# Kernel optimization log

Hardware: AMD Instinct MI355X
Metric: run time of the kernel (lower is better)

## Reference

```python
import math
import jax, jax.numpy as jnp
from jax import lax
import numpy as np

D_MODEL = 2048
BATCH = 8
SEQ = 2048
DEPTH = 4
DEC_BATCH = 32
DEC_SEQ = 64
PAST_LEN = 1024

CHUNK = 64
D_MIX = D_MODEL
A_HEADS = 4
A_HEAD_DIM = 128
A_WIDTH = A_HEADS * A_HEAD_DIM
IDX_HEADS = 16
IDX_DIM = 64
DSA_TOPK = 256
B_HEADS = 4
B_HEAD_DIM = 128
B_WIDTH = B_HEADS * B_HEAD_DIM
B_PREV_CHUNKS = 8
B_WIN = B_PREV_CHUNKS * CHUNK
REL_CLIP = 128
C_WIDTH = D_MIX - A_WIDTH - B_WIDTH
C_HEAD_DIM = 64
C_HEADS = C_WIDTH // C_HEAD_DIM
C_GROUPS = 4
C_STATE = 128
CONV_W = 4
CONV_DIM = C_WIDTH + 2 * C_GROUPS * C_STATE
D_FF = 4 * D_MODEL
ROPE_THETA = 500000.0
EPS = 1e-5

_COLS = (A_WIDTH, A_WIDTH, A_WIDTH, IDX_HEADS * IDX_DIM, IDX_DIM, IDX_HEADS,
         B_WIDTH, B_WIDTH, B_WIDTH,
         C_WIDTH, CONV_DIM, C_HEADS)
SPLIT_OFFSETS = tuple(int(v) for v in np.cumsum(_COLS)[:-1])
IN_COLS = int(sum(_COLS))


def rms_norm(x, w):
    x32 = x.astype(jnp.float32)
    y = x32 * lax.rsqrt(jnp.mean(x32 * x32, axis=-1, keepdims=True) + EPS)
    return y.astype(x.dtype) * w


def partial_rope(x, pos):
    d = x.shape[-1]
    rot = d // 4
    half = rot // 2
    inv = ROPE_THETA ** (-jnp.arange(half, dtype=jnp.float32) * 2.0 / rot)
    ang = pos.astype(jnp.float32)[:, None] * inv[None, :]
    cos = jnp.cos(ang)[None, :, None, :]
    sin = jnp.sin(ang)[None, :, None, :]
    x32 = x.astype(jnp.float32)
    x1, x2 = x32[..., :half], x32[..., half:rot]
    out = jnp.concatenate([x1 * cos - x2 * sin, x2 * cos + x1 * sin, x32[..., rot:]], axis=-1)
    return out.astype(x.dtype)


def dsa_select_attend(q, qi, wi, k, v, ki, limit, topk):
    S = k.shape[1]
    d = q.shape[-1]
    idx_logits = jnp.einsum('bqhd,bsd->bqhs', qi, ki).astype(jnp.float32) * IDX_DIM ** -0.5
    score = jnp.einsum('bqhs,bqh->bqs', jax.nn.relu(idx_logits), wi.astype(jnp.float32))
    admissible = jnp.arange(S) < limit
    score = jnp.where(admissible[None, None, :], score, -jnp.inf)
    _, sel = lax.top_k(score, topk)
    valid = sel < limit
    kg = jax.vmap(lambda kk, ii: kk[ii])(k, sel)
    vg = jax.vmap(lambda vv, ii: vv[ii])(v, sel)
    logits = jnp.einsum('bqhd,bqkhd->bhqk', q, kg).astype(jnp.float32) * d ** -0.5
    logits = jnp.where(valid[:, None, :, :], logits, -jnp.inf)
    p = jax.nn.softmax(logits, axis=-1).astype(v.dtype)
    return jnp.einsum('bhqk,bqkhd->bqhd', p, vg)


def dsa_prompt(q, qi, wi, k, v, ki):
    b, t = q.shape[:2]
    nc = t // CHUNK
    topk = min(DSA_TOPK, t // 4)

    def one_chunk(c):
        s0 = c * CHUNK
        sl = lambda a: lax.dynamic_slice_in_dim(a, s0, CHUNK, axis=1)
        return dsa_select_attend(sl(q), sl(qi), sl(wi), k, v, ki, s0 + CHUNK, topk)

    o = lax.map(one_chunk, jnp.arange(nc))
    return jnp.moveaxis(o, 0, 1).reshape(b, t, A_HEADS, A_HEAD_DIM)


def dsa_sample(q, qi, wi, k, v, ki):
    L = k.shape[1]
    topk = min(DSA_TOPK, L // 4)

    def one_seq(a):
        return dsa_select_attend(*[z[None] for z in a], L, topk)[0]

    return lax.map(one_seq, (q, qi, wi, k, v, ki))


def rel_bias(table, rel):
    return table[:, jnp.clip(rel, -REL_CLIP, REL_CLIP) + REL_CLIP]


def band_attn_prompt(q, k, v, table):
    b, t, h, d = q.shape
    nc = t // CHUNK
    nb = B_PREV_CHUNKS + 1
    qc = q.reshape(b, nc, CHUNK, h, d)
    pad = ((0, 0), (B_WIN, 0), (0, 0), (0, 0))
    kc = jnp.pad(k, pad).reshape(b, nc + B_PREV_CHUNKS, CHUNK, h, d)
    vc = jnp.pad(v, pad).reshape(b, nc + B_PREV_CHUNKS, CHUNK, h, d)
    band_idx = jnp.arange(nc)[:, None] + jnp.arange(nb)[None, :]
    kb = kc[:, band_idx].reshape(b, nc, nb * CHUNK, h, d)
    vb = vc[:, band_idx].reshape(b, nc, nb * CHUNK, h, d)
    j = jnp.arange(nb * CHUNK)
    rel = (B_WIN + jnp.arange(CHUNK))[:, None] - j[None, :]
    valid = (jnp.arange(nc)[:, None] * CHUNK - B_WIN + j[None, :]) >= 0
    logits = jnp.einsum('bcqhd,bckhd->bchqk', qc, kb).astype(jnp.float32) * d ** -0.5
    logits = logits + rel_bias(table, rel).astype(jnp.float32)[None, None]
    logits = jnp.where(valid[None, :, None, None, :], logits, -jnp.inf)
    p = jax.nn.softmax(logits, axis=-1).astype(v.dtype)
    o = jnp.einsum('bchqk,bckhd->bcqhd', p, vb)
    return o.reshape(b, t, h, d)


def band_attn_sample(q, k_new, v_new, k_buf, v_buf, table):
    t = q.shape[1]
    d = q.shape[-1]
    nbuf = k_buf.shape[1]
    k = jnp.concatenate([k_buf, k_new], axis=1)
    v = jnp.concatenate([v_buf, v_new], axis=1)
    rel = (nbuf + jnp.arange(t))[:, None] - jnp.arange(nbuf + t)[None, :]
    logits = jnp.einsum('bqhd,bkhd->bhqk', q, k).astype(jnp.float32) * d ** -0.5
    logits = logits + rel_bias(table, rel).astype(jnp.float32)[None]
    p = jax.nn.softmax(logits, axis=-1).astype(v.dtype)
    return jnp.einsum('bhqk,bkhd->bqhd', p, v)


def causal_dwconv(x, buf, w, bias):
    t = x.shape[1]
    xp = jnp.concatenate([buf, x], axis=1)
    y = bias + xp[:, 0:t] * w[0]
    for j in range(1, CONV_W):
        y = y + xp[:, j:j + t] * w[j]
    return y, xp[:, -(CONV_W - 1):]


def segsum(a):
    T = a.shape[-1]
    cs = jnp.cumsum(a, axis=-1)
    seg = cs[..., :, None] - cs[..., None, :]
    mask = jnp.tril(jnp.ones((T, T), dtype=bool))
    return jnp.where(mask, seg, -jnp.inf)


def ssd_scan(x, dt, a, bm, cm, h0, block):
    b, L, H, P = x.shape
    nc = L // block
    xd = (x * dt[..., None]).reshape(b, nc, block, H, P)
    ad = (dt * a).reshape(b, nc, block, H).transpose(0, 3, 1, 2)
    bm = bm.reshape(b, nc, block, H, -1)
    cm = cm.reshape(b, nc, block, H, -1)
    a_cs = jnp.cumsum(ad, axis=-1)
    decay_in = jnp.exp(segsum(ad))
    cb = jnp.einsum('bclhn,bcshn->bhcls', cm, bm)
    y_diag = jnp.einsum('bhcls,bcshp->bclhp', cb * decay_in, xd)
    decay_to_end = jnp.exp(a_cs[..., -1:] - a_cs)
    chunk_states = jnp.einsum('bclhn,bhcl,bclhp->bchpn', bm, decay_to_end, xd)
    states = jnp.concatenate([h0[:, None], chunk_states], axis=1)
    chunk_decay = jnp.exp(segsum(jnp.pad(a_cs[..., -1], ((0, 0), (0, 0), (1, 0)))))
    states = jnp.einsum('bhzc,bchpn->bzhpn', chunk_decay, states)
    h_in, h_last = states[:, :-1], states[:, -1]
    y_off = jnp.einsum('bclhn,bchpn,bhcl->bclhp', cm, h_in, jnp.exp(a_cs))
    return (y_diag + y_off).reshape(b, L, H, P), h_last


def ssd_mixer(z, xbc, dt_raw, conv_buf, h0, conv_w, conv_b, dt_bias, a_log, d_skip, gate_norm, block):
    f32 = jnp.float32
    b, t = z.shape[:2]
    xbc_c, new_buf = causal_dwconv(xbc, conv_buf, conv_w, conv_b)
    xbc_c = jax.nn.silu(xbc_c)
    xs, bs, cs = jnp.split(xbc_c, [C_WIDTH, C_WIDTH + C_GROUPS * C_STATE], axis=-1)
    rep = C_HEADS // C_GROUPS
    xs = xs.reshape(b, t, C_HEADS, C_HEAD_DIM).astype(f32)
    bs = jnp.repeat(bs.reshape(b, t, C_GROUPS, C_STATE).astype(f32), rep, axis=2)
    cs = jnp.repeat(cs.reshape(b, t, C_GROUPS, C_STATE).astype(f32), rep, axis=2)
    dt = jax.nn.softplus(dt_raw.astype(f32) + dt_bias.astype(f32))
    a = -jnp.exp(a_log.astype(f32))
    y, h_last = ssd_scan(xs, dt, a, bs, cs, h0.astype(f32), block)
    y = (y + d_skip.astype(f32)[:, None] * xs).reshape(b, t, C_WIDTH)
    g = (y * jax.nn.silu(z.astype(f32))).reshape(b, t, C_GROUPS, C_WIDTH // C_GROUPS)
    g = g * lax.rsqrt(jnp.mean(g * g, axis=-1, keepdims=True) + EPS)
    out = g.reshape(b, t, C_WIDTH).astype(z.dtype) * gate_norm
    return out, h_last.astype(z.dtype), new_buf


def trunk_layer(x, pos, lw, past):
    (norm1, w_in, w_out, b_rel, conv_w, conv_b, dt_bias, a_log, d_skip, gate_norm,
     norm2, w_up, w_down) = lw
    b, t, _ = x.shape
    h = rms_norm(x, norm1)
    proj = jnp.einsum('btd,de->bte', h, w_in)
    aq, ak, av, iq, ik, iw, bq, bk, bv, cz, cxbc, cdt = jnp.split(proj, SPLIT_OFFSETS, axis=-1)
    aq = partial_rope(aq.reshape(b, t, A_HEADS, A_HEAD_DIM), pos)
    ak = partial_rope(ak.reshape(b, t, A_HEADS, A_HEAD_DIM), pos)
    av = av.reshape(b, t, A_HEADS, A_HEAD_DIM)
    iq = partial_rope(iq.reshape(b, t, IDX_HEADS, IDX_DIM), pos)
    ik = partial_rope(ik.reshape(b, t, 1, IDX_DIM), pos)[:, :, 0]
    iw = iw * IDX_HEADS ** -0.5
    bq = bq.reshape(b, t, B_HEADS, B_HEAD_DIM)
    bk = bk.reshape(b, t, B_HEADS, B_HEAD_DIM)
    bv = bv.reshape(b, t, B_HEADS, B_HEAD_DIM)
    if past is None:
        o_a = dsa_prompt(aq, iq, iw, ak, av, ik)
        o_b = band_attn_prompt(bq, bk, bv, b_rel)
        conv_buf = jnp.zeros((b, CONV_W - 1, CONV_DIM), x.dtype)
        h0 = jnp.zeros((b, C_HEADS, C_HEAD_DIM, C_STATE), jnp.float32)
        block = CHUNK
        nkeep = min(B_WIN, t)
        b_k_rows, b_v_rows = bk[:, t - nkeep:], bv[:, t - nkeep:]
    else:
        pk, pv, pki, pbk, pbv, ph, pconv = past
        o_a = dsa_sample(aq, iq, iw,
                         jnp.concatenate([pk, ak], axis=1),
                         jnp.concatenate([pv, av], axis=1),
                         jnp.concatenate([pki, ik], axis=1))
        o_b = band_attn_sample(bq, bk, bv, pbk, pbv, b_rel)
        conv_buf, h0, block = pconv, ph, t
        b_k_rows, b_v_rows = bk, bv
    o_c, h_last, conv_new = ssd_mixer(cz, cxbc, cdt, conv_buf, h0, conv_w, conv_b,
                                      dt_bias, a_log, d_skip, gate_norm, block)
    mix = jnp.concatenate([o_a.reshape(b, t, A_WIDTH), o_b.reshape(b, t, B_WIDTH), o_c], axis=-1)
    x = x + jnp.einsum('bte,ed->btd', mix, w_out)
    u = jax.nn.relu(jnp.einsum('btd,df->btf', rms_norm(x, norm2), w_up))
    x = x + jnp.einsum('btf,fd->btd', jnp.square(u), w_down)
    return x, (ak, av, ik, b_k_rows, b_v_rows, h_last, conv_new)


def stack_states(states):
    return [jnp.stack([s[i] for s in states], axis=0) for i in range(7)]


def setup_inputs(seed: int = 0) -> dict:
    key = jax.random.key(seed)
    ks = jax.random.split(key, 24)
    f32 = jnp.float32
# ... rest of the reference not shown
```

## Files before the change

### kernel.hip

```cpp
#include <hip/hip_runtime.h>
#include <cstdio>
#include <cstdint>
#include <cstddef>
namespace pg8 {
#define PG8_LAS __attribute__((address_space(3)))
typedef unsigned short bf16_t;
typedef short bf16x8 __attribute__((ext_vector_type(8)));
typedef float f32x4 __attribute__((ext_vector_type(4)));
typedef unsigned u32x4 __attribute__((ext_vector_type(4)));
constexpr int BM = 256, BK = 64, HALF = 128, HTB = HALF * BK * 2  , STAGE_BYTES = 8 * HTB, NXCD = 8, WGM = 8;

__host__ __device__ __forceinline__ int lds_byte(int r, int c) { const int st = (r >> 4) * 2 + (c >> 5), rr = r & 15, cc = c & 31, ob = rr * 64 + cc * 2; return st * 1024 + (ob ^ (((ob >> 9) & 1) << 5)); }
__host__ __device__ __forceinline__ void stage_rc(int b, int& R, int& C) { const int st = b / 1024, sb = b % 1024, swz = sb ^ (((sb >> 9) & 1) << 5); R = (st >> 1) * 16 + swz / 64; C = (st & 1) * 32 + (swz % 64) / 2; }
__host__ __device__ __forceinline__ int perm32(int rho) { const int n = rho >> 4, i = rho & 15; return 8 * (i >> 2) + 4 * n + (i & 3); }

struct Unit { int pm, pn, kq; };
struct Gemm { const bf16_t* A; const bf16_t* Bt; int M, N, K, ld; };

struct StaticOrder {
    int nM, nN, nwg, G, c;
    __host__ __device__ void init(int M, int N, int G_, int c_) { nM = M / BM; nN = N / BM; nwg = nM * nN; G = G_; c = c_; }
    __host__ __device__ bool next(int i, Unit& u) const {
        const long L = (long)i * G + c; if (L >= nwg) return false;
        int wgid = (int)L; { const int q = nwg / NXCD, r = nwg % NXCD, xcd = wgid % NXCD, off = wgid / NXCD; wgid = (xcd < r ? xcd * (q + 1) : r * (q + 1) + (xcd - r) * q) + off; }
// ... 9 lines not shown
    __host__ __device__ void init(int pm0_, int npm_, int nN_, int nsplit_, int G_, int c_) { pm0 = pm0_; npm = npm_; nN = nN_; nsplit = nsplit_; G = G_; c = c_; }
    __host__ __device__ bool next(int i, Unit& u) const {
        const long L = (long)i * G + c; if (L >= (long)npm * nN * nsplit) return false;
        const int w = (int)L; u.kq = w % nsplit; u.pn = (w / nsplit) % nN; u.pm = pm0 + w / (nsplit * nN); return true;
    }
    __device__ __forceinline__ void a_ready(const Unit&) const {}
    __device__ __forceinline__ void done(const Unit&) const {}
};

typedef float f32x2_t __attribute__((ext_vector_type(2)));
typedef __bf16 bf16x2_t __attribute__((ext_vector_type(2)));
__device__ __forceinline__ unsigned cvt_pk_bf16(float lo, float hi) { f32x2_t v = {lo, hi}; bf16x2_t b = __builtin_convertvector(v, bf16x2_t); return __builtin_bit_cast(unsigned, b); }

template <int ACT  > struct EpiBf16 {
    static constexpr bool PERM = true, AFTER_DRAIN = false;
    bf16_t* O; int ldc;
    __device__ __forceinline__ void operator()(const f32x4 (&acc)[2][2][4][2], const Unit& u, int wr, int wc, int fr, int fq) const {
        const int row0 = u.pm * BM + wr * 64 + fr; const int col0 = u.pn * BM + wc * 32 + 8 * fq;
#pragma unroll
        for (int ai = 0; ai < 2; ++ai)
#pragma unroll
            for (int m = 0; m < 4; ++m) { bf16_t* rowp = O + (size_t)(row0 + ai * HALF + m * 16) * ldc + col0;
#pragma unroll
                for (int bj = 0; bj < 2; ++bj) { f32x4 v0 = acc[ai][bj][m][0], v1 = acc[ai][bj][m][1];
                    if (ACT == 1) {
#pragma unroll
                        for (int j = 0; j < 4; ++j) { const float a = v0[j] > 0.f ? v0[j] : 0.f, b = v1[j] > 0.f ? v1[j] : 0.f; v0[j] = a * a; v1[j] = b * b; } }
                    u32x4 w; w.x = cvt_pk_bf16(v0[0], v0[1]); w.y = cvt_pk_bf16(v0[2], v0[3]); w.z = cvt_pk_bf16(v1[0], v1[1]); w.w = cvt_pk_bf16(v1[2], v1[3]);
                    *(u32x4*)(rowp + bj * HALF) = w; } }
    }
};
struct EpiResF32 {
    static constexpr bool PERM = false, AFTER_DRAIN = false;
    float* X; int ldc;
    __device__ __forceinline__ void operator()(const f32x4 (&acc)[2][2][4][2], const Unit& u, int wr, int wc, int fr, int fq) const {
        const int row0 = u.pm * BM + wr * 64 + fr, col0 = u.pn * BM + wc * 32 + 4 * fq;
#pragma unroll
        for (int ai = 0; ai < 2; ++ai)
#pragma unroll
// ... 30 lines not shown
                    for (int bj = 0; bj < 2; ++bj)
#pragma unroll
                        for (int n = 0; n < 2; ++n) *(f32x4*)(rowp + bj * HALF + n * 16) = b[bj][n] + acc[ai][bj][m][n];
                    asm volatile("" ::: "memory"); }
        } else {
            float* base = P + (size_t)(u.kq - 1) * pstride;
#pragma unroll
            for (int ai = 0; ai < 2; ++ai)
#pragma unroll
                for (int m = 0; m < 4; ++m) { float* rowp = base + (size_t)(rowa - row0 + ai * HALF + m * 16) * ldc + col0;
#pragma unroll
                    for (int bj = 0; bj < 2; ++bj)
#pragma unroll
                        for (int n = 0; n < 2; ++n) *(f32x4*)(rowp + bj * HALF + n * 16) = acc[ai][bj][m][n]; }
        }
    }
};
template <class Epi, class Sched, bool ALIGN_EPI = false, bool SP2 = false>
__device__ __forceinline__ void gemm_phase(PG8_LAS unsigned char* lds, const Gemm g, const Sched& S, const Epi& E) {
    int tid_ = threadIdx.x; asm volatile("" : "+v"(tid_));
    const int tid = tid_, wid = __builtin_amdgcn_readfirstlane(tid >> 6), lane = tid & 63, wr = wid >> 2, wc = wid & 3, fr = lane & 15, fq = lane >> 4;
    const int K = g.K, nt = K / BK, ld = g.ld;
    unsigned voffA[2], voffB[2];
#pragma unroll
    for (int i = 0; i < 2; ++i) { int R, C; stage_rc(tid * 16 + i * 8192, R, C); const int Rb = Epi::PERM ? ((R & ~31) + perm32(R & 31)) : R;
        voffA[i] = (unsigned)(R * ld + C) * 2u; voffB[i] = (unsigned)(Rb * ld + C) * 2u; }
    const size_t kstep = (size_t)(BK * 2);
    const size_t hstep = (size_t)HALF * ld * 2;
    const size_t tstep = 2 * hstep;
    const unsigned ldsw = (unsigned)wid * 1024u;
// ... 142 lines not shown
constexpr size_t W_IN_B = (size_t)INP * DM * 2, W_OUT_B = (size_t)DM * DM * 2, W_UP_B = (size_t)DFF * DM * 2, W_DN_B = (size_t)DM * DFF * 2, W_LAYER_B = W_IN_B + W_OUT_B + W_UP_B + W_DN_B;
static_assert(W_LAYER_B == 101 * MiB, "weights per layer");
constexpr size_t WS_X = WS_W + DEPTH * W_LAYER_B;
constexpr size_t WS_H = WS_X + (size_t)NTOK * DM * 4;
constexpr size_t WS_MIX = WS_H + (size_t)NTOK * DM * 2;
constexpr size_t WS_PU = WS_MIX + (size_t)NTOK * DM * 2;
constexpr size_t WS_XBC = WS_PU + (size_t)NTOK * DFF * 2;
constexpr size_t WS_G = WS_XBC + (size_t)NTOK * 2048 * 2;
constexpr size_t WS_DTS = WS_G + (size_t)NTOK * 1024 * 4;
constexpr size_t WS_CAK = WS_DTS + 2 * MiB;
constexpr size_t WS_CAV = WS_CAK + (size_t)DBAT * PAST * 512 * 2;
constexpr size_t WS_CBK = WS_CAV + (size_t)DBAT * PAST * 512 * 2;
constexpr size_t WS_CBV = WS_CBK + (size_t)DBAT * BWIN * 512 * 2;
constexpr size_t WS_CKI = WS_CBV + (size_t)DBAT * BWIN * 512 * 2;
constexpr size_t WS_SC = WS_CKI + (size_t)DBAT * PAST * 64 * 2;
constexpr size_t WS_END = WS_SC + (size_t)256 * 64 * 2048 * 4;
static_assert(WS_END == 1356 * MiB, "ws map");
constexpr int CW_BAR = 4096;
constexpr int CW_Q = 16384;

constexpr int RING_BYTES = 155648, LDSCTL_OFF = RING_BYTES, LDS_BYTES = 157696;
constexpr int ATT_SEL = 0;
constexpr int ATT_K = 16384, KSTR = 1040, ATT_V = ATT_K + 2 * 32 * KSTR, VSTR = 1088, ATT_END = ATT_V + 2 * 32 * VSTR;
constexpr int CSTR = 272, XSTR = 144, MSTR = 144, HSTR = 272;
constexpr int SSD_CS = 0, SSD_BS = SSD_CS + 64 * CSTR, SSD_XD = SSD_BS + 64 * CSTR, SSD_XDW = SSD_XD + 64 * XSTR, SSD_MS = SSD_XDW + 64 * XSTR,
              SSD_HS = SSD_MS + 64 * MSTR, SSD_VEC = SSD_HS + 2 * 64 * HSTR, SSD_Y = SSD_VEC + 1024, YSTR = 272, SSD_END = SSD_Y + 64 * YSTR;
static_assert(ATT_END <= RING_BYTES && SSD_END <= RING_BYTES, "phase scratch fits the ring region");

DI float bf2f(bf16 v) { return __uint_as_float(((unsigned)v) << 16); }
DI unsigned pk2(float lo, float hi) { return pg8::cvt_pk_bf16(lo, hi); }
DI bf16 f2bf(float f) { return (bf16)(pk2(f, 0.f) & 0xffffu); }
DI float wave_sum(float v) {
#pragma unroll
    for (int o = 1; o < 64; o <<= 1) v += __shfl_xor(v, o);
    return v;
}
// ... 85 lines not shown
DI bf16* ws_bf(const Ctx& C, size_t off) { return (bf16*)(C.ws + off); }
DI float* ws_f(const Ctx& C, size_t off) { return (float*)(C.ws + off); }
DI bf16* w_in_t(const Ctx& C, int l)  { return (bf16*)(C.ws + WS_W + (size_t)l * W_LAYER_B); }
DI bf16* w_out_t(const Ctx& C, int l) { return (bf16*)(C.ws + WS_W + (size_t)l * W_LAYER_B + W_IN_B); }
DI bf16* w_up_t(const Ctx& C, int l)  { return (bf16*)(C.ws + WS_W + (size_t)l * W_LAYER_B + W_IN_B + W_OUT_B); }
DI bf16* w_dn_t(const Ctx& C, int l)  { return (bf16*)(C.ws + WS_W + (size_t)l * W_LAYER_B + W_IN_B + W_OUT_B + W_UP_B); }

DI int q_next(const Ctx& C, unsigned* head) {
    volatile LAS int* slot = (volatile LAS int*)(C.lds + LDSCTL_OFF + 64);
    __syncthreads();
    if (C.tid == 0) *slot = (int)__hip_atomic_fetch_add(head, 1u, __ATOMIC_RELAXED, __HIP_MEMORY_SCOPE_AGENT);
    __syncthreads();
    return *slot;
}

DI void p0_transpose_item(const float* W, int K, int N, bf16* WT, LAS float* scr, int item, int lane) {
    const int nblk = N / 32, kb = item / nblk, nb = item % nblk, k0 = 64 * kb, n0 = 32 * nb;
#pragma unroll 8
    for (int i = 0; i < 32; ++i) { const int kk = 2 * i + (lane >> 5); scr[kk * 33 + (lane & 31)] = W[(size_t)(k0 + kk) * N + n0 + (lane & 31)]; }
    asm volatile("s_waitcnt lgkmcnt(0)" ::: "memory");
    const int c = lane & 7;
#pragma unroll
    for (int j = 0; j < 4; ++j) { const int n = (lane >> 3) + 8 * j; const LAS float* s = scr + (8 * c) * 33 + n;
        u32x4 o; o.x = pk2(s[0 * 33], s[1 * 33]); o.y = pk2(s[2 * 33], s[3 * 33]); o.z = pk2(s[4 * 33], s[5 * 33]); o.w = pk2(s[6 * 33], s[7 * 33]);
        *(u32x4*)(WT + (size_t)(n0 + n) * K + k0 + 8 * c) = o; }
    asm volatile("s_waitcnt lgkmcnt(0)" ::: "memory");
}
DI void rms_row(const float* src, float* xcopy, const float* w, bf16* outb, float* outf, int lane, const float* part = nullptr, size_t pstride = 0) {
    f32x4 v[8]; float ss = 0.f;
#pragma unroll
    for (int j = 0; j < 8; ++j) { v[j] = ((const f32x4*)src)[lane + 64 * j];
        if (part) { v[j] += ((const f32x4*)part)[lane + 64 * j]; v[j] += ((const f32x4*)(part + pstride))[lane + 64 * j]; v[j] += ((const f32x4*)(part + 2 * pstride))[lane + 64 * j]; }
        ss += (v[j].x * v[j].x + v[j].y * v[j].y) + (v[j].z * v[j].z + v[j].w * v[j].w); }
    if (xcopy) {
#pragma unroll
        for (int j = 0; j < 8; ++j) ((f32x4*)xcopy)[lane + 64 * j] = v[j];
    }
    ss = wave_sum(ss);
    const float rs = 1.0f / sqrtf(ss * (1.0f / DM) + EPS);
#pragma unroll
    for (int j = 0; j < 8; ++j) { const f32x4 wv = ((const f32x4*)w)[lane + 64 * j]; const f32x4 o = v[j] * rs * wv;
        if (outb) { u32x2 p; p.x = pk2(o.x, o.y); p.y = pk2(o.z, o.w); ((u32x2*)outb)[lane + 64 * j] = p; }
        if (outf) ((f32x4*)outf)[lane + 64 * j] = o; }
}
DI void sincos_tab(float ang, float& c, float& s) {
    const double a = (double)ang; const double kq = rint(a * 0.63661977236758134308); const double x = a - kq * 1.57079632679489661923; const double x2 = x * x;
    const double sn = x * (1.0 + x2 * (-1.0 / 6 + x2 * (1.0 / 120 + x2 * (-1.0 / 5040 + x2 * (1.0 / 362880 + x2 * (-1.0 / 39916800 + x2 * (1.0 / 6227020800.0)))))));
    const double cn = 1.0 + x2 * (-0.5 + x2 * (1.0 / 24 + x2 * (-1.0 / 720 + x2 * (1.0 / 40320 + x2 * (-1.0 / 3628800 + x2 * (1.0 / 479001600 + x2 * (-1.0 / 87178291200.0)))))));
    const int q = ((int)kq) & 3;
    const double cc = (q == 0) ? cn : (q == 1) ? -sn : (q == 2) ? -cn : sn;
    const double sc = (q == 0) ? sn : (q == 1) ? cn : (q == 2) ? -sn : -cn;
    c = (float)cc; s = (float)sc;
}
DI void p0_prologue(const Ctx& C, const Args& A) {
    LAS float* scr = (LAS float*)(C.lds + C.wave * 16384);
    const int gw = C.bid * NWAVES + C.wave, NGW = C.G * NWAVES;
    constexpr int I_IN = (DM / 64) * (INC / 32), I_OUT = (DM / 64) * (DM / 32), I_UP = (DM / 64) * (DFF / 32), I_DN = (DFF / 64) * (DM / 32), I_L = I_IN + I_OUT + I_UP + I_DN;
    for (int it = gw; it < DEPTH * I_L; it += NGW) {
        const int l = it / I_L; int r = it % I_L;
        if (r < I_IN) { p0_transpose_item(A.in[10] + (size_t)l * DM * INC, DM, INC, w_in_t(C, l), scr, r, C.lane); continue; } r -= I_IN;
        if (r < I_OUT) { p0_transpose_item(A.in[11] + (size_t)l * DM * DM, DM, DM, w_out_t(C, l), scr, r, C.lane); continue; } r -= I_OUT;
        if (r < I_UP) { p0_transpose_item(A.in[20] + (size_t)l * DM * DFF, DM, DFF, w_up_t(C, l), scr, r, C.lane); continue; } r -= I_UP;
        p0_transpose_item(A.in[21] + (size_t)l * DFF * DM, DFF, DM, w_dn_t(C, l), scr, r, C.lane);
    }
    { const int gt = C.bid * NTHR + C.tid, NGT = C.G * NTHR; constexpr int CH_L = (INP - INC) * DM / 8;
      for (int i = gt; i < DEPTH * CH_L; i += NGT) { const int l = i / CH_L, c = i % CH_L; ((u32x4*)(w_in_t(C, l) + (size_t)INC * DM))[c] = (u32x4){0u, 0u, 0u, 0u}; }
      float* ra = ws_f(C, WS_ROPE); float* ri = ra + 2048 * 16 * 2;
      for (int i = gt; i < 2048 * 24; i += NGT) { const int pos = i / 24, k = i % 24; const bool isa = k < 16; const int fi = isa ? k : k - 16;
          const double ex = isa ? (double)fi / 16.0 : (double)fi / 8.0; const float inv = (float)exp2(-ex * 18.931568569324174  );
          const float ang = (float)pos * inv; float c, s; sincos_tab(ang, c, s);
          float* dst = isa ? ra + (pos * 16 + fi) * 2 : ri + (pos * 8 + fi) * 2; dst[0] = c; dst[1] = s; } }
    for (int m = gw; m < NTOK; m += NGW) { const float* src = m < NTP ? A.in[0] + (size_t)m * DM : A.in[1] + (size_t)(m - NTP) * DM;
        rms_row(src, ws_f(C, WS_X) + (size_t)m * DM, A.in[9], ws_bf(C, WS_H) + (size_t)m * DM, nullptr, C.lane); }
}

struct M0Row { unsigned ra1, ra2, ri1, ri2, rk1, rk2; u32x4 cak, cav, cik, cbk, cbv, xb[4]; f32x4 tA, tI; bf16 dt; };
DI void m0_decode(int r, bool& smp, int& b, int& t, int& pos) { smp = r >= NTP; if (!smp) { b = r >> 11; t = r & 2047; pos = t; } else { const int rr = r - NTP; b = rr >> 6; t = rr & 63; pos = PAST + t; } }
DI void m0_load(const Ctx& C, int r, int lane, M0Row& R) {
    const bf16* P = ws_bf(C, WS_PU) + (size_t)r * INP;
    bool smp; int b, t, pos; m0_decode(r, smp, b, t, pos);
    { const int h8 = lane >> 3, j = lane & 7; const bf16* p = P + (h8 < 4 ? C_AQ + h8 * 128 : C_AK + (h8 - 4) * 128) + 2 * j; R.ra1 = *(const unsigned*)p; R.ra2 = *(const unsigned*)(p + 16); }
    { const int h16 = lane >> 2, j = lane & 3; const bf16* p = P + C_IQ + h16 * 64 + 2 * j; R.ri1 = *(const unsigned*)p; R.ri2 = *(const unsigned*)(p + 8); }
    if (lane < 4) { const bf16* p = P + C_IK + 2 * lane; R.rk1 = *(const unsigned*)p; R.rk2 = *(const unsigned*)(p + 8); }
    if (lane < 48) R.cak = *(const u32x4*)(P + C_AK + (lane / 12) * 128 + 32 + (lane % 12) * 8);
    R.cav = *(const u32x4*)(P + C_AV + lane * 8);
    if (lane >= 8 && lane < 14) R.cik = *(const u32x4*)(P + C_IK + 16 + (lane - 8) * 8);
    if (smp || t >= SEQ - BWIN) { R.cbk = *(const u32x4*)(P + C_BK + lane * 8); R.cbv = *(const u32x4*)(P + C_BV + lane * 8); }
    if (lane < 16) R.dt = P[C_DT + lane];
// ... 420 lines not shown
    if (w >= 4) { const int nb = w - 4;
#pragma unroll
        for (int pb = 0; pb < 2; ++pb)
#pragma unroll
            for (int i = 0; i < 16; ++i) hout[(32 * pb + crow(i, hh)) * 128 + 32 * nb + r] = Hacc[pb][i]; }
}

DI void gate_norm_phase(const Ctx& C, const Args& A, int l) {
    const int gw = C.bid * NWAVES + C.wave, NGW = C.G * NWAVES; const float* gn = A.in[18] + (size_t)l * 1024;
    for (int m = gw; m < NTOK; m += NGW) { const float* grow = ws_f(C, WS_G) + (size_t)m * 1024; bf16* orow = ws_bf(C, WS_MIX) + (size_t)m * DM + 1024;
#pragma unroll
        for (int g = 0; g < 4; ++g) { const f32x4 v = ((const f32x4*)grow)[g * 64 + C.lane]; const float ss = wave_sum((v.x * v.x + v.y * v.y) + (v.z * v.z + v.w * v.w));
            const float rs = 1.0f / sqrtf(ss * (1.0f / 256.f) + EPS); const f32x4 wv = ((const f32x4*)gn)[g * 64 + C.lane]; const f32x4 o = v * rs * wv;
            u32x2 p; p.x = pk2(o.x, o.y); p.y = pk2(o.z, o.w); ((u32x2*)orow)[g * 64 + C.lane] = p; } }
}
DI void norm_phase(const Ctx& C, const float* w, bf16* outb, float* outf) {
    const int gw = C.bid * NWAVES + C.wave, NGW = C.G * NWAVES;
    for (int m = gw; m < NTOK; m += NGW) { float* xr = ws_f(C, WS_X) + (size_t)m * DM; const bool sp = m >= NTP;
        rms_row(xr, sp ? xr : nullptr, w, outb ? outb + (size_t)m * DM : nullptr, outf ? outf + (size_t)m * DM : nullptr, C.lane, sp ? ws_f(C, WS_G) + (size_t)(m - NTP) * DM : nullptr, (size_t)NTS * DM); }
}

#ifndef MK_ONE_LAUNCH
#define MK_ONE_LAUNCH 1
#endif
#ifndef PHASE_MASK
#define PHASE_MASK 0xFFFF
#endif
#define EN(k) (((PHASE_MASK) >> (k)) & 1)
constexpr int PH_PER_LAYER = 9, NPHASE = 1 + DEPTH * PH_PER_LAYER;
__global__ void __launch_bounds__(NTHR, 2) fwd(Args args) {
    extern __shared__ __attribute__((aligned(16))) unsigned char lds_raw[];
    Ctx C;
    C.lds = (LAS unsigned char*)lds_raw;
    C.tid = threadIdx.x; C.lane = C.tid & 63; C.wave = __builtin_amdgcn_readfirstlane(C.tid >> 6); C.G = gridDim.x; C.bid = blockIdx.x;
    C.ws = args.ws; C.out = args.out; C.ctl = (unsigned*)(args.ws + WS_CTL);
    const Args& A = args;
    for (int u = C.tid; u < (LDS_BYTES - LDSCTL_OFF) / 4; u += NTHR) ((LAS unsigned*)(C.lds + LDSCTL_OFF))[u] = 0u;
    __syncthreads();
    const int lo = args.ph_lo, hi = args.ph_hi;
    const bool multi = (hi - lo) > 1;
    XcdBarrier bar; bar.bar = C.ctl + CW_BAR; bar.x = 0; bar.st = (volatile LAS unsigned*)(C.lds + LDSCTL_OFF);
    if (multi) bar = xcd_barrier_post(C.ctl + CW_BAR, (volatile LAS unsigned*)(C.lds + LDSCTL_OFF));
#define IN(k) (lo <= (k) && (k) < hi)
#define FRESH() do { int t_ = threadIdx.x; asm volatile("" : "+v"(t_)); C.tid = t_; C.lane = t_ & 63; int w_ = __builtin_amdgcn_readfirstlane(t_ >> 6); asm volatile("" : "+s"(w_)); C.wave = w_; } while (0)
#define SEAM(k) do { if (IN((k) + 1)) xcd_barrier(bar); } while (0)

    if (EN(0) && IN(0)) { p0_prologue(C, A);
#if defined(PROBE_P02)
        __syncthreads(); p0_prologue(C, A);
#endif
        SEAM(0); }
#pragma unroll 1
    for (int l = 0; l < DEPTH; ++l) {
        const int pb = 1 + PH_PER_LAYER * l;
        if (EN(1) && IN(pb + 0)) { FRESH();
            pg8::Gemm g{ws_bf(C, WS_H), w_in_t(C, l), NTOK, INP, DM, DM}; pg8::StaticOrder S; S.init(NTOK, INP, C.G, C.bid);
            pg8::EpiBf16<0> E{ws_bf(C, WS_PU), INP};
            pg8::gemm_phase<pg8::EpiBf16<0>, pg8::StaticOrder, true, true>(C.lds, g, S, E);
            SEAM(pb + 0);
        }
        if (EN(2) && IN(pb + 1)) { FRESH();
            m0_phase(C, A, l); SEAM(pb + 1); }
        if (IN(pb + 2)) { FRESH();
            unsigned* qh = C.ctl + CW_Q + 64 * (l * 4);
            if (EN(3)) for (;;) { const int u = q_next(C, qh); if (u >= NB * 16) break;
                ssd_unit(C, A, l, (u >> 4) * SEQ, SEQ / 64, u & 15, nullptr, C.out + OFF_P_SSM + ((size_t)(l * NB + (u >> 4)) * 16 + (u & 15)) * 8192); }
            if (EN(4)) for (;;) { const int u = q_next(C, qh + 64); if (u >= 288) break; dsa_unit(C, l, u); }
            if (EN(5)) for (;;) { const int u = q_next(C, qh + 128); if (u >= 288) break; band_unit(C, A, l, u); }
            if (EN(3)) for (;;) { const int u = q_next(C, qh + 192); if (u >= DBAT * 16) break;
                ssd_unit(C, A, l, NTP + (u >> 4) * DSEQ, 1, u & 15, A.in[7] + ((size_t)(l * DBAT + (u >> 4)) * 16 + (u & 15)) * 8192, C.out + OFF_S_SSM + ((size_t)(l * DBAT + (u >> 4)) * 16 + (u & 15)) * 8192); }
#if defined(PROBE_MIXK)
            { unsigned* qh2 = C.ctl + CW_Q + 64 * (16 + l * 4);
            if (PROBE_MIXK & 1) for (;;) { const int u = q_next(C, qh2); if (u >= NB * 16) break;
                ssd_unit(C, A, l, (u >> 4) * SEQ, SEQ / 64, u & 15, nullptr, C.out + OFF_P_SSM + ((size_t)(l * NB + (u >> 4)) * 16 + (u & 15)) * 8192); }
            if (PROBE_MIXK & 2) for (;;) { const int u = q_next(C, qh2 + 64); if (u >= 288) break; dsa_unit(C, l, u); }
            if (PROBE_MIXK & 4) for (;;) { const int u = q_next(C, qh2 + 128); if (u >= 288) break; band_unit(C, A, l, u); }
            if (PROBE_MIXK & 8) for (;;) { const int u = q_next(C, qh2 + 192); if (u >= DBAT * 16) break;
                ssd_unit(C, A, l, NTP + (u >> 4) * DSEQ, 1, u & 15, A.in[7] + ((size_t)(l * DBAT + (u >> 4)) * 16 + (u & 15)) * 8192, C.out + OFF_S_SSM + ((size_t)(l * DBAT + (u >> 4)) * 16 + (u & 15)) * 8192); } }
#endif
            SEAM(pb + 2);
        }
        if (EN(6) && IN(pb + 3)) { FRESH(); gate_norm_phase(C, A, l); SEAM(pb + 3); }
        if (EN(7) && IN(pb + 4)) { FRESH();
            { pg8::Gemm g{ws_bf(C, WS_MIX), w_out_t(C, l), NTP, DM, DM, DM}; pg8::StaticOrder S; S.init(NTP, DM, C.G, C.bid);
              pg8::EpiResF32 E{ws_f(C, WS_X), DM};
              pg8::gemm_phase<pg8::EpiResF32, pg8::StaticOrder, true, true>(C.lds, g, S, E); }
            __syncthreads();
            { pg8::Gemm g{ws_bf(C, WS_MIX), w_out_t(C, l), NTOK, DM, DM / 4, DM}; pg8::SplitOrder S; S.init(NTP / 256, NTS / 256, DM / 256, 4, C.G, C.bid);
              pg8::EpiSplitRes E{ws_f(C, WS_X), DM, ws_f(C, WS_G), (size_t)NTS * DM, NTP};
              pg8::gemm_phase<pg8::EpiSplitRes, pg8::SplitOrder, true, true>(C.lds, g, S, E); }
            SEAM(pb + 4);
        }
        if (EN(8) && IN(pb + 5)) { FRESH(); norm_phase(C, A.in[19] + (size_t)l * DM, ws_bf(C, WS_H), nullptr); SEAM(pb + 5); }
        if (EN(9) && IN(pb + 6)) { FRESH();
            pg8::Gemm g{ws_bf(C, WS_H), w_up_t(C, l), NTOK, DFF, DM, DM}; pg8::StaticOrder S; S.init(NTOK, DFF, C.G, C.bid);
            pg8::EpiBf16<1> E{ws_bf(C, WS_PU), DFF};
            pg8::gemm_phase<pg8::EpiBf16<1>, pg8::StaticOrder, true, true>(C.lds, g, S, E);
#if defined(PROBE_UP2)
            __syncthreads(); pg8::gemm_phase<pg8::EpiBf16<1>, pg8::StaticOrder, true, true>(C.lds, g, S, E);
#endif
            SEAM(pb + 6);
        }
        if (EN(10) && IN(pb + 7)) { FRESH();
            { pg8::Gemm g{ws_bf(C, WS_PU), w_dn_t(C, l), NTP, DM, DFF, DFF}; pg8::StaticOrder S; S.init(NTP, DM, C.G, C.bid);
              pg8::EpiResF32 E{ws_f(C, WS_X), DM};
              pg8::gemm_phase<pg8::EpiResF32, pg8::StaticOrder, true, true>(C.lds, g, S, E); }
            __syncthreads();
            { pg8::Gemm g{ws_bf(C, WS_PU), w_dn_t(C, l), NTOK, DM, DFF / 4, DFF}; pg8::SplitOrder S; S.init(NTP / 256, NTS / 256, DM / 256, 4, C.G, C.bid);
              pg8::EpiSplitRes E{ws_f(C, WS_X), DM, ws_f(C, WS_G), (size_t)NTS * DM, NTP};
              pg8::gemm_phase<pg8::EpiSplitRes, pg8::SplitOrder, true, true>(C.lds, g, S, E); }
            SEAM(pb + 7);
        }
        if (EN(8) && IN(pb + 8)) { FRESH();
            if (l + 1 < DEPTH) norm_phase(C, A.in[9] + (size_t)(l + 1) * DM, ws_bf(C, WS_H), nullptr);
            else norm_phase(C, A.in[22], nullptr, C.out);
            SEAM(pb + 8);
        }
    }
#undef IN
#undef SEAM
}

extern "C" void kernel_launch(void* const* d_in, const int* in_sizes, int n_in, void* d_out, int out_size, void* d_ws, size_t ws_size, hipStream_t stream) {
    static int grid = 0;
    if (grid == 0) {
        if (n_in != 23 || in_sizes[0] != NTP * DM || (size_t)out_size != OUT_TOTAL || ws_size < WS_END) {
            fprintf(stderr, "kernel_launch: unexpected shapes (n_in %d, in0 %d, out %d, ws %zu; need ws >= %zu); nothing launched\n", n_in, n_in > 0 ? in_sizes[0] : -1, out_size, ws_size, (size_t)WS_END); grid = -1; return; }
        int dev = 0, cus = 0, per_cu = 0;
        if (hipGetDevice(&dev) != hipSuccess || hipDeviceGetAttribute(&cus, hipDeviceAttributeMultiprocessorCount, dev) != hipSuccess) { fprintf(stderr, "kernel_launch: device query failed\n"); grid = -1; return; }
        if (hipFuncSetAttribute((const void*)fwd, hipFuncAttributeMaxDynamicSharedMemorySize, LDS_BYTES) != hipSuccess) { fprintf(stderr, "kernel_launch: hipFuncSetAttribute failed\n"); grid = -1; return; }
        if (hipOccupancyMaxActiveBlocksPerMultiprocessor(&per_cu, (const void*)fwd, NTHR, LDS_BYTES) != hipSuccess || per_cu < 1)
// ... 19 lines not shown
```

Baseline: 10.11 ms.

## Fold RMSNorm into GEMM epilogues and keep residual stream in bf16

Folds the RMSNorm weight vectors into the transposed W_in and W_up weights. Each row's reciprocal RMS is applied in the input and up-projection GEMM epilogues, using per-tile sum-of-squares partials written by the residual GEMM epilogues. This removes the standalone post-attention norm phase, cutting one grid-wide phase per layer. The residual stream moves from fp32 to bf16, the out-projection split-K path is dropped in favour of one full GEMM, and the down-projection split partials are summed in a reduced norm pass over decode rows. The trade-off is less accuracy from bf16 residual accumulation, plus an extra barrier and a table reduction in each GEMM epilogue.

```diff
diff --git a/kernel.hip b/kernel.hip
--- a/kernel.hip
+++ b/kernel.hip
@@ -47,15 +47,26 @@
 
 template <int ACT  > struct EpiBf16 {
     static constexpr bool PERM = true, AFTER_DRAIN = false;
-    bf16_t* O; int ldc;
+    bf16_t* O; int ldc; const float* SSQ; float invk, eps; PG8_LAS float* tab;
     __device__ __forceinline__ void operator()(const f32x4 (&acc)[2][2][4][2], const Unit& u, int wr, int wc, int fr, int fq) const {
         const int row0 = u.pm * BM + wr * 64 + fr; const int col0 = u.pn * BM + wc * 32 + 8 * fq;
+        { const int t = threadIdx.x;
+          if (t < 256) { const f32x4* p = (const f32x4*)(SSQ + (size_t)(u.pm * BM + t) * 32); f32x4 a = p[0];
+#pragma unroll
+              for (int j = 1; j < 8; ++j) a += p[j];
+              tab[t] = 1.0f / sqrtf(((a.x + a.y) + (a.z + a.w)) * invk + eps); }
+          asm volatile("s_waitcnt lgkmcnt(0)" ::: "memory"); __builtin_amdgcn_s_barrier(); asm volatile("" ::: "memory"); }
+        float rs[2][4];
 #pragma unroll
         for (int ai = 0; ai < 2; ++ai)
 #pragma unroll
+            for (int m = 0; m < 4; ++m) rs[ai][m] = tab[wr * 64 + fr + ai * HALF + m * 16];
+#pragma unroll
+        for (int ai = 0; ai < 2; ++ai)
+#pragma unroll
             for (int m = 0; m < 4; ++m) { bf16_t* rowp = O + (size_t)(row0 + ai * HALF + m * 16) * ldc + col0;
 #pragma unroll
-                for (int bj = 0; bj < 2; ++bj) { f32x4 v0 = acc[ai][bj][m][0], v1 = acc[ai][bj][m][1];
+                for (int bj = 0; bj < 2; ++bj) { f32x4 v0 = acc[ai][bj][m][0] * rs[ai][m], v1 = acc[ai][bj][m][1] * rs[ai][m];
                     if (ACT == 1) {
 #pragma unroll
                         for (int j = 0; j < 4; ++j) { const float a = v0[j] > 0.f ? v0[j] : 0.f, b = v1[j] > 0.f ? v1[j] : 0.f; v0[j] = a * a; v1[j] = b * b; } }
@@ -116,6 +127,49 @@
 #pragma unroll
                         for (int n = 0; n < 2; ++n) *(f32x4*)(rowp + bj * HALF + n * 16) = acc[ai][bj][m][n]; }
         }
+    }
+};
+
+struct EpiResBf16 {
+    static constexpr bool PERM = true, AFTER_DRAIN = false;
+    bf16_t* X; int ldc; float* SSQ; int emit;
+    __device__ __forceinline__ void operator()(const f32x4 (&acc)[2][2][4][2], const Unit& u, int wr, int wc, int fr, int fq) const {
+        const int row0 = u.pm * BM + wr * 64 + fr, col0 = u.pn * BM + wc * 32 + 8 * fq;
+#pragma unroll
+        for (int ai = 0; ai < 2; ++ai)
+#pragma unroll
+            for (int m = 0; m < 4; ++m) { const int row = row0 + ai * HALF + m * 16; bf16_t* rowp = X + (size_t)row * ldc + col0;
+                u32x4 b[2]; float ss = 0.f;
+#pragma unroll
+                for (int bj = 0; bj < 2; ++bj) b[bj] = *(const u32x4*)(rowp + bj * HALF);
+#pragma unroll
+                for (int bj = 0; bj < 2; ++bj) { float v[8];
+#pragma unroll
+                    for (int j = 0; j < 4; ++j) { v[2 * j] = __uint_as_float(b[bj][j] << 16); v[2 * j + 1] = __uint_as_float(b[bj][j] & 0xffff0000u); }
+#pragma unroll
+                    for (int j = 0; j < 4; ++j) { v[j] += acc[ai][bj][m][0][j]; v[4 + j] += acc[ai][bj][m][1][j]; }
+#pragma unroll
+                    for (int j = 0; j < 8; ++j) ss += v[j] * v[j];
+                    u32x4 w; w.x = cvt_pk_bf16(v[0], v[1]); w.y = cvt_pk_bf16(v[2], v[3]); w.z = cvt_pk_bf16(v[4], v[5]); w.w = cvt_pk_bf16(v[6], v[7]);
+                    *(u32x4*)(rowp + bj * HALF) = w; }
+                if (emit) { ss += __shfl_xor(ss, 16); ss += __shfl_xor(ss, 32); if (fq == 0) SSQ[(size_t)row * 32 + u.pn * 4 + wc] = ss; }
+                asm volatile("" ::: "memory"); }
+    }
+};
+struct EpiSplitPart {
+    static constexpr bool PERM = false, AFTER_DRAIN = false;
+    float* P; int ldc; size_t pstride; int row0;
+    __device__ __forceinline__ void operator()(const f32x4 (&acc)[2][2][4][2], const Unit& u, int wr, int wc, int fr, int fq) const {
+        const int rowa = u.pm * BM + wr * 64 + fr, col0 = u.pn * BM + wc * 32 + 4 * fq;
+        float* base = P + (size_t)u.kq * pstride;
+#pragma unroll
+        for (int ai = 0; ai < 2; ++ai)
+#pragma unroll
+            for (int m = 0; m < 4; ++m) { float* rowp = base + (size_t)(rowa - row0 + ai * HALF + m * 16) * ldc + col0;
+#pragma unroll
+                for (int bj = 0; bj < 2; ++bj)
+#pragma unroll
+                    for (int n = 0; n < 2; ++n) *(f32x4*)(rowp + bj * HALF + n * 16) = acc[ai][bj][m][n]; }
     }
 };
 template <class Epi, class Sched, bool ALIGN_EPI = false, bool SP2 = false>
@@ -288,12 +342,13 @@
 constexpr size_t WS_CBV = WS_CBK + (size_t)DBAT * BWIN * 512 * 2;
 constexpr size_t WS_CKI = WS_CBV + (size_t)DBAT * BWIN * 512 * 2;
 constexpr size_t WS_SC = WS_CKI + (size_t)DBAT * PAST * 64 * 2;
-constexpr size_t WS_END = WS_SC + (size_t)256 * 64 * 2048 * 4;
-static_assert(WS_END == 1356 * MiB, "ws map");
+constexpr size_t WS_SSQ1 = WS_SC + (size_t)256 * 64 * 2048 * 4, WS_SSQ2 = WS_SSQ1 + 3 * MiB;
+constexpr size_t WS_END = WS_SSQ2 + 3 * MiB;
+static_assert(WS_END == 1362 * MiB, "ws map");
 constexpr int CW_BAR = 4096;
 constexpr int CW_Q = 16384;
 
-constexpr int RING_BYTES = 155648, LDSCTL_OFF = RING_BYTES, LDS_BYTES = 157696;
+constexpr int RING_BYTES = 155648, LDSCTL_OFF = RING_BYTES, LDS_RSTD = LDSCTL_OFF + 1024, LDS_BYTES = 157696;
 constexpr int ATT_SEL = 0;
 constexpr int ATT_K = 16384, KSTR = 1040, ATT_V = ATT_K + 2 * 32 * KSTR, VSTR = 1088, ATT_END = ATT_V + 2 * 32 * VSTR;
 constexpr int CSTR = 272, XSTR = 144, MSTR = 144, HSTR = 272;
@@ -409,10 +464,10 @@
     return *slot;
 }
 
-DI void p0_transpose_item(const float* W, int K, int N, bf16* WT, LAS float* scr, int item, int lane) {
+DI void p0_transpose_item(const float* W, int K, int N, bf16* WT, LAS float* scr, int item, int lane, const float* kscale = nullptr) {
     const int nblk = N / 32, kb = item / nblk, nb = item % nblk, k0 = 64 * kb, n0 = 32 * nb;
 #pragma unroll 8
-    for (int i = 0; i < 32; ++i) { const int kk = 2 * i + (lane >> 5); scr[kk * 33 + (lane & 31)] = W[(size_t)(k0 + kk) * N + n0 + (lane & 31)]; }
+    for (int i = 0; i < 32; ++i) { const int kk = 2 * i + (lane >> 5); const float sc = kscale ? kscale[k0 + kk] : 1.0f; scr[kk * 33 + (lane & 31)] = W[(size_t)(k0 + kk) * N + n0 + (lane & 31)] * sc; }
     asm volatile("s_waitcnt lgkmcnt(0)" ::: "memory");
     const int c = lane & 7;
 #pragma unroll
@@ -421,22 +476,37 @@
         *(u32x4*)(WT + (size_t)(n0 + n) * K + k0 + 8 * c) = o; }
     asm volatile("s_waitcnt lgkmcnt(0)" ::: "memory");
 }
-DI void rms_row(const float* src, float* xcopy, const float* w, bf16* outb, float* outf, int lane, const float* part = nullptr, size_t pstride = 0) {
-    f32x4 v[8]; float ss = 0.f;
-#pragma unroll
-    for (int j = 0; j < 8; ++j) { v[j] = ((const f32x4*)src)[lane + 64 * j];
-        if (part) { v[j] += ((const f32x4*)part)[lane + 64 * j]; v[j] += ((const f32x4*)(part + pstride))[lane + 64 * j]; v[j] += ((const f32x4*)(part + 2 * pstride))[lane + 64 * j]; }
-        ss += (v[j].x * v[j].x + v[j].y * v[j].y) + (v[j].z * v[j].z + v[j].w * v[j].w); }
-    if (xcopy) {
-#pragma unroll
-        for (int j = 0; j < 8; ++j) ((f32x4*)xcopy)[lane + 64 * j] = v[j];
-    }
+DI void row_ssq_slots(float ss, float* slots, int lane) { if (lane < 32) slots[lane] = lane == 0 ? ss : 0.f; }
+DI void p0_row(const float* src, bf16* xrow, float* slots, int lane) {
+    float ss = 0.f;
+#pragma unroll
+    for (int j = 0; j < 4; ++j) { const f32x4 a = ((const f32x4*)src)[2 * (lane + 64 * j)], b = ((const f32x4*)src)[2 * (lane + 64 * j) + 1];
+        ss += (a.x * a.x + a.y * a.y) + (a.z * a.z + a.w * a.w) + (b.x * b.x + b.y * b.y) + (b.z * b.z + b.w * b.w);
+        u32x4 o; o.x = pk2(a.x, a.y); o.y = pk2(a.z, a.w); o.z = pk2(b.x, b.y); o.w = pk2(b.z, b.w); ((u32x4*)xrow)[lane + 64 * j] = o; }
+    row_ssq_slots(wave_sum(ss), slots, lane);
+}
+DI void res_row(bf16* xrow, const float* part, size_t pstride, int mode, float* slots, const float* w, float* outf, int lane) {
+    float v[4][8]; float ss = 0.f;
+#pragma unroll
+    for (int j = 0; j < 4; ++j) { unpack8(((const u32x4*)xrow)[lane + 64 * j], v[j]);
+        if (part) {
+#pragma unroll
+            for (int k = 0; k < 4; ++k) { const float* pp = part + k * pstride + 8 * (lane + 64 * j); const f32x4 a = *(const f32x4*)pp, b = *(const f32x4*)(pp + 4);
+                v[j][0] += a.x; v[j][1] += a.y; v[j][2] += a.z; v[j][3] += a.w; v[j][4] += b.x; v[j][5] += b.y; v[j][6] += b.z; v[j][7] += b.w; } }
+#pragma unroll
+        for (int k = 0; k < 8; ++k) ss += v[j][k] * v[j][k]; }
     ss = wave_sum(ss);
-    const float rs = 1.0f / sqrtf(ss * (1.0f / DM) + EPS);
-#pragma unroll
-    for (int j = 0; j < 8; ++j) { const f32x4 wv = ((const f32x4*)w)[lane + 64 * j]; const f32x4 o = v[j] * rs * wv;
-        if (outb) { u32x2 p; p.x = pk2(o.x, o.y); p.y = pk2(o.z, o.w); ((u32x2*)outb)[lane + 64 * j] = p; }
-        if (outf) ((f32x4*)outf)[lane + 64 * j] = o; }
+    if (mode == 0) {
+#pragma unroll
+        for (int j = 0; j < 4; ++j) ((u32x4*)xrow)[lane + 64 * j] = pack8(v[j]);
+        row_ssq_slots(ss, slots, lane);
+    } else {
+        const float rs = 1.0f / sqrtf(ss * (1.0f / DM) + EPS);
+#pragma unroll
+        for (int j = 0; j < 4; ++j) { const float* wp = w + 8 * (lane + 64 * j); const f32x4 w0 = *(const f32x4*)wp, w1 = *(const f32x4*)(wp + 4); float* op = outf + 8 * (lane + 64 * j);
+            *(f32x4*)op = (f32x4){v[j][0] * rs * w0.x, v[j][1] * rs * w0.y, v[j][2] * rs * w0.z, v[j][3] * rs * w0.w};
+            *(f32x4*)(op + 4) = (f32x4){v[j][4] * rs * w1.x, v[j][5] * rs * w1.y, v[j][6] * rs * w1.z, v[j][7] * rs * w1.w}; }
+    }
 }
 DI void sincos_tab(float ang, float& c, float& s) {
     const double a = (double)ang; const double kq = rint(a * 0.63661977236758134308); const double x = a - kq * 1.57079632679489661923; const double x2 = x * x;
@@ -453,9 +523,9 @@
     constexpr int I_IN = (DM / 64) * (INC / 32), I_OUT = (DM / 64) * (DM / 32), I_UP = (DM / 64) * (DFF / 32), I_DN = (DFF / 64) * (DM / 32), I_L = I_IN + I_OUT + I_UP + I_DN;
     for (int it = gw; it < DEPTH * I_L; it += NGW) {
         const int l = it / I_L; int r = it % I_L;
-        if (r < I_IN) { p0_transpose_item(A.in[10] + (size_t)l * DM * INC, DM, INC, w_in_t(C, l), scr, r, C.lane); continue; } r -= I_IN;
+        if (r < I_IN) { p0_transpose_item(A.in[10] + (size_t)l * DM * INC, DM, INC, w_in_t(C, l), scr, r, C.lane, A.in[9] + (size_t)l * DM); continue; } r -= I_IN;
         if (r < I_OUT) { p0_transpose_item(A.in[11] + (size_t)l * DM * DM, DM, DM, w_out_t(C, l), scr, r, C.lane); continue; } r -= I_OUT;
-        if (r < I_UP) { p0_transpose_item(A.in[20] + (size_t)l * DM * DFF, DM, DFF, w_up_t(C, l), scr, r, C.lane); continue; } r -= I_UP;
+        if (r < I_UP) { p0_transpose_item(A.in[20] + (size_t)l * DM * DFF, DM, DFF, w_up_t(C, l), scr, r, C.lane, A.in[19] + (size_t)l * DM); continue; } r -= I_UP;
         p0_transpose_item(A.in[21] + (size_t)l * DFF * DM, DFF, DM, w_dn_t(C, l), scr, r, C.lane);
     }
     { const int gt = C.bid * NTHR + C.tid, NGT = C.G * NTHR; constexpr int CH_L = (INP - INC) * DM / 8;
@@ -466,7 +536,7 @@
           const float ang = (float)pos * inv; float c, s; sincos_tab(ang, c, s);
           float* dst = isa ? ra + (pos * 16 + fi) * 2 : ri + (pos * 8 + fi) * 2; dst[0] = c; dst[1] = s; } }
     for (int m = gw; m < NTOK; m += NGW) { const float* src = m < NTP ? A.in[0] + (size_t)m * DM : A.in[1] + (size_t)(m - NTP) * DM;
-        rms_row(src, ws_f(C, WS_X) + (size_t)m * DM, A.in[9], ws_bf(C, WS_H) + (size_t)m * DM, nullptr, C.lane); }
+        p0_row(src, ws_bf(C, WS_X) + (size_t)m * DM, ws_f(C, WS_SSQ1) + (size_t)m * 32, C.lane); }
 }
 
 struct M0Row { unsigned ra1, ra2, ri1, ri2, rk1, rk2; u32x4 cak, cav, cik, cbk, cbv, xb[4]; f32x4 tA, tI; bf16 dt; };
@@ -917,11 +987,12 @@
             const float rs = 1.0f / sqrtf(ss * (1.0f / 256.f) + EPS); const f32x4 wv = ((const f32x4*)gn)[g * 64 + C.lane]; const f32x4 o = v * rs * wv;
             u32x2 p; p.x = pk2(o.x, o.y); p.y = pk2(o.z, o.w); ((u32x2*)orow)[g * 64 + C.lane] = p; } }
 }
-DI void norm_phase(const Ctx& C, const float* w, bf16* outb, float* outf) {
+DI void norm_phase(const Ctx& C, int rlo, int mode, const float* w) {
     const int gw = C.bid * NWAVES + C.wave, NGW = C.G * NWAVES;
-    for (int m = gw; m < NTOK; m += NGW) { float* xr = ws_f(C, WS_X) + (size_t)m * DM; const bool sp = m >= NTP;
-        rms_row(xr, sp ? xr : nullptr, w, outb ? outb + (size_t)m * DM : nullptr, outf ? outf + (size_t)m * DM : nullptr, C.lane, sp ? ws_f(C, WS_G) + (size_t)(m - NTP) * DM : nullptr, (size_t)NTS * DM); }
-}
+    for (int m = rlo + gw; m < NTOK; m += NGW)
+        res_row(ws_bf(C, WS_X) + (size_t)m * DM, m >= NTP ? ws_f(C, WS_G) + (size_t)(m - NTP) * DM : nullptr, (size_t)NTS * DM, mode, ws_f(C, WS_SSQ1) + (size_t)m * 32, w, C.out + (size_t)m * DM, C.lane);
+}
+DI void zero_f32(const Ctx& C, float* p, int n) { for (int i = C.bid * NTHR + C.tid; i < n; i += C.G * NTHR) p[i] = 0.f; }
 
 #ifndef MK_ONE_LAUNCH
 #define MK_ONE_LAUNCH 1
@@ -930,7 +1001,7 @@
 #define PHASE_MASK 0xFFFF
 #endif
 #define EN(k) (((PHASE_MASK) >> (k)) & 1)
-constexpr int PH_PER_LAYER = 9, NPHASE = 1 + DEPTH * PH_PER_LAYER;
+constexpr int PH_PER_LAYER = 8, NPHASE = 1 + DEPTH * PH_PER_LAYER;
 __global__ void __launch_bounds__(NTHR, 2) fwd(Args args) {
     extern __shared__ __attribute__((aligned(16))) unsigned char lds_raw[];
     Ctx C;
@@ -957,13 +1028,12 @@
     for (int l = 0; l < DEPTH; ++l) {
         const int pb = 1 + PH_PER_LAYER * l;
         if (EN(1) && IN(pb + 0)) { FRESH();
-            pg8::Gemm g{ws_bf(C, WS_H), w_in_t(C, l), NTOK, INP, DM, DM}; pg8::StaticOrder S; S.init(NTOK, INP, C.G, C.bid);
-            pg8::EpiBf16<0> E{ws_bf(C, WS_PU), INP};
+            pg8::Gemm g{ws_bf(C, WS_X), w_in_t(C, l), NTOK, INP, DM, DM}; pg8::StaticOrder S; S.init(NTOK, INP, C.G, C.bid);
+            pg8::EpiBf16<0> E{ws_bf(C, WS_PU), INP, ws_f(C, WS_SSQ1), 1.0f / DM, EPS, (LAS float*)(C.lds + LDS_RSTD)};
             pg8::gemm_phase<pg8::EpiBf16<0>, pg8::StaticOrder, true, true>(C.lds, g, S, E);
             SEAM(pb + 0);
         }
-        if (EN(2) && IN(pb + 1)) { FRESH();
-            m0_phase(C, A, l); SEAM(pb + 1); }
+        if (EN(2) && IN(pb + 1)) { FRESH(); m0_phase(C, A, l); SEAM(pb + 1); }
         if (IN(pb + 2)) { FRESH();
             unsigned* qh = C.ctl + CW_Q + 64 * (l * 4);
             if (EN(3)) for (;;) { const int u = q_next(C, qh); if (u >= NB * 16) break;
@@ -972,52 +1042,35 @@
             if (EN(5)) for (;;) { const int u = q_next(C, qh + 128); if (u >= 288) break; band_unit(C, A, l, u); }
             if (EN(3)) for (;;) { const int u = q_next(C, qh + 192); if (u >= DBAT * 16) break;
                 ssd_unit(C, A, l, NTP + (u >> 4) * DSEQ, 1, u & 15, A.in[7] + ((size_t)(l * DBAT + (u >> 4)) * 16 + (u & 15)) * 8192, C.out + OFF_S_SSM + ((size_t)(l * DBAT + (u >> 4)) * 16 + (u & 15)) * 8192); }
-#if defined(PROBE_MIXK)
-            { unsigned* qh2 = C.ctl + CW_Q + 64 * (16 + l * 4);
-            if (PROBE_MIXK & 1) for (;;) { const int u = q_next(C, qh2); if (u >= NB * 16) break;
-                ssd_unit(C, A, l, (u >> 4) * SEQ, SEQ / 64, u & 15, nullptr, C.out + OFF_P_SSM + ((size_t)(l * NB + (u >> 4)) * 16 + (u & 15)) * 8192); }
-            if (PROBE_MIXK & 2) for (;;) { const int u = q_next(C, qh2 + 64); if (u >= 288) break; dsa_unit(C, l, u); }
-            if (PROBE_MIXK & 4) for (;;) { const int u = q_next(C, qh2 + 128); if (u >= 288) break; band_unit(C, A, l, u); }
-            if (PROBE_MIXK & 8) for (;;) { const int u = q_next(C, qh2 + 192); if (u >= DBAT * 16) break;
-                ssd_unit(C, A, l, NTP + (u >> 4) * DSEQ, 1, u & 15, A.in[7] + ((size_t)(l * DBAT + (u >> 4)) * 16 + (u & 15)) * 8192, C.out + OFF_S_SSM + ((size_t)(l * DBAT + (u >> 4)) * 16 + (u & 15)) * 8192); } }
-#endif
             SEAM(pb + 2);
         }
         if (EN(6) && IN(pb + 3)) { FRESH(); gate_norm_phase(C, A, l); SEAM(pb + 3); }
         if (EN(7) && IN(pb + 4)) { FRESH();
-            { pg8::Gemm g{ws_bf(C, WS_MIX), w_out_t(C, l), NTP, DM, DM, DM}; pg8::StaticOrder S; S.init(NTP, DM, C.G, C.bid);
-              pg8::EpiResF32 E{ws_f(C, WS_X), DM};
-              pg8::gemm_phase<pg8::EpiResF32, pg8::StaticOrder, true, true>(C.lds, g, S, E); }
-            __syncthreads();
-            { pg8::Gemm g{ws_bf(C, WS_MIX), w_out_t(C, l), NTOK, DM, DM / 4, DM}; pg8::SplitOrder S; S.init(NTP / 256, NTS / 256, DM / 256, 4, C.G, C.bid);
-              pg8::EpiSplitRes E{ws_f(C, WS_X), DM, ws_f(C, WS_G), (size_t)NTS * DM, NTP};
-              pg8::gemm_phase<pg8::EpiSplitRes, pg8::SplitOrder, true, true>(C.lds, g, S, E); }
+            pg8::Gemm g{ws_bf(C, WS_MIX), w_out_t(C, l), NTOK, DM, DM, DM}; pg8::StaticOrder S; S.init(NTOK, DM, C.G, C.bid);
+            pg8::EpiResBf16 E{ws_bf(C, WS_X), DM, ws_f(C, WS_SSQ2), 1};
+            pg8::gemm_phase<pg8::EpiResBf16, pg8::StaticOrder, true, true>(C.lds, g, S, E);
             SEAM(pb + 4);
         }
-        if (EN(8) && IN(pb + 5)) { FRESH(); norm_phase(C, A.in[19] + (size_t)l * DM, ws_bf(C, WS_H), nullptr); SEAM(pb + 5); }
-        if (EN(9) && IN(pb + 6)) { FRESH();
-            pg8::Gemm g{ws_bf(C, WS_H), w_up_t(C, l), NTOK, DFF, DM, DM}; pg8::StaticOrder S; S.init(NTOK, DFF, C.G, C.bid);
-            pg8::EpiBf16<1> E{ws_bf(C, WS_PU), DFF};
+        if (EN(9) && IN(pb + 5)) { FRESH();
+            pg8::Gemm g{ws_bf(C, WS_X), w_up_t(C, l), NTOK, DFF, DM, DM}; pg8::StaticOrder S; S.init(NTOK, DFF, C.G, C.bid);
+            pg8::EpiBf16<1> E{ws_bf(C, WS_PU), DFF, ws_f(C, WS_SSQ2), 1.0f / DM, EPS, (LAS float*)(C.lds + LDS_RSTD)};
             pg8::gemm_phase<pg8::EpiBf16<1>, pg8::StaticOrder, true, true>(C.lds, g, S, E);
-#if defined(PROBE_UP2)
-            __syncthreads(); pg8::gemm_phase<pg8::EpiBf16<1>, pg8::StaticOrder, true, true>(C.lds, g, S, E);
-#endif
-            SEAM(pb + 6);
-        }
-        if (EN(10) && IN(pb + 7)) { FRESH();
+            SEAM(pb + 5);
+        }
+        if (EN(10) && IN(pb + 6)) { FRESH();
             { pg8::Gemm g{ws_bf(C, WS_PU), w_dn_t(C, l), NTP, DM, DFF, DFF}; pg8::StaticOrder S; S.init(NTP, DM, C.G, C.bid);
-              pg8::EpiResF32 E{ws_f(C, WS_X), DM};
-              pg8::gemm_phase<pg8::EpiResF32, pg8::StaticOrder, true, true>(C.lds, g, S, E); }
+              pg8::EpiResBf16 E{ws_bf(C, WS_X), DM, ws_f(C, WS_SSQ1), l + 1 < DEPTH ? 1 : 0};
+              pg8::gemm_phase<pg8::EpiResBf16, pg8::StaticOrder, true, true>(C.lds, g, S, E); }
             __syncthreads();
             { pg8::Gemm g{ws_bf(C, WS_PU), w_dn_t(C, l), NTOK, DM, DFF / 4, DFF}; pg8::SplitOrder S; S.init(NTP / 256, NTS / 256, DM / 256, 4, C.G, C.bid);
-              pg8::EpiSplitRes E{ws_f(C, WS_X), DM, ws_f(C, WS_G), (size_t)NTS * DM, NTP};
-              pg8::gemm_phase<pg8::EpiSplitRes, pg8::SplitOrder, true, true>(C.lds, g, S, E); }
+              pg8::EpiSplitPart E{ws_f(C, WS_G), DM, (size_t)NTS * DM, NTP};
+              pg8::gemm_phase<pg8::EpiSplitPart, pg8::SplitOrder, true, true>(C.lds, g, S, E); }
+            SEAM(pb + 6);
+        }
+        if (EN(8) && IN(pb + 7)) { FRESH();
+            if (l + 1 < DEPTH) norm_phase(C, NTP, 0, nullptr);
+            else norm_phase(C, 0, 1, A.in[22]);
             SEAM(pb + 7);
-        }
-        if (EN(8) && IN(pb + 8)) { FRESH();
-            if (l + 1 < DEPTH) norm_phase(C, A.in[9] + (size_t)(l + 1) * DM, ws_bf(C, WS_H), nullptr);
-            else norm_phase(C, A.in[22], nullptr, C.out);
-            SEAM(pb + 8);
         }
     }
 #undef IN
```

After: 10.02 ms. No clear change (-0.9%).
